# Performance work log

Hardware: AMD Instinct MI355X
Metric: run time of the kernel (lower is better)

## Reference

```python
import jax, jax.numpy as jnp
from jax import lax

D_MODEL = 2048
BATCH = 1
SEQ = 8192
DEPTH = 2

GRID_W = 64
CTX_LEN = 256
HEAD_DIM = 128
N_BRANCH = 4
BRANCH_W = D_MODEL // N_BRANCH
A_HEADS = BRANCH_W // HEAD_DIM
A_KV_HEADS = A_HEADS // 2
KV_W = A_KV_HEADS * HEAD_DIM
ROPE_THETA = 10000.0
ROPE_HALF = HEAD_DIM // 4
Q_BLOCK = 128
B_GROUPS = 4
B_GROUP_W = BRANCH_W // B_GROUPS
POOL_WINDOWS = (2, 4, 8, 16)
C_GROUPS = 4
C_GROUP_W = BRANCH_W // C_GROUPS
C_CHUNK = 128
D_HEADS = BRANCH_W // HEAD_DIM
NA_WIN_H = 8
NA_WIN_W = 16
FFN_HIDDEN = -(-(8 * D_MODEL) // (3 * 256)) * 256
EPS = 1e-6

A_Q0 = 0
A_K0 = A_Q0 + A_HEADS * HEAD_DIM
A_V0 = A_K0 + KV_W
A_END = A_V0 + KV_W
B0 = A_END
B_END = B0 + BRANCH_W
C_U0 = B_END
C_V0 = C_U0 + BRANCH_W
C_END = C_V0 + BRANCH_W
D_Q0 = C_END
D_K0 = D_Q0 + D_HEADS * HEAD_DIM
D_V0 = D_K0 + D_HEADS * HEAD_DIM
D_END = D_V0 + D_HEADS * HEAD_DIM
G0 = D_END
IN_COLS = G0 + N_BRANCH * D_MODEL


def _rms(x, g):
    xf = x.astype(jnp.float32)
    y = xf * lax.rsqrt(jnp.mean(xf * xf, axis=-1, keepdims=True) + EPS)
    return (y * g.astype(jnp.float32)).astype(x.dtype)


def _layernorm(x, g, b):
    xf = x.astype(jnp.float32)
    mu = jnp.mean(xf, axis=-1, keepdims=True)
    var = jnp.mean(jnp.square(xf - mu), axis=-1, keepdims=True)
    y = (xf - mu) * lax.rsqrt(var + EPS) * g.astype(jnp.float32) + b.astype(jnp.float32)
    return y.astype(x.dtype)


def _modulate(h, shift, scale):
    return h * (1.0 + scale) + shift


def _heads(a):
    return a.reshape(a.shape[:-1] + (-1, HEAD_DIM))


def _rope_tables(n):
    t = jnp.arange(n)
    row = (t // GRID_W).astype(jnp.float32)
    col = (t % GRID_W).astype(jnp.float32)
    inv = ROPE_THETA ** (-jnp.arange(ROPE_HALF, dtype=jnp.float32) / ROPE_HALF)
    ang = jnp.concatenate([row[:, None] * inv, col[:, None] * inv], axis=-1)
    return jnp.cos(ang), jnp.sin(ang)


def _apply_rope(x, cos, sin):
    b, n, h, d = x.shape
    xr = x.reshape(b, n, h, 2, 2, ROPE_HALF)
    x1, x2 = xr[..., 0, :], xr[..., 1, :]
    cs = cos.reshape(n, 2, ROPE_HALF)[None, :, None].astype(x.dtype)
    sn = sin.reshape(n, 2, ROPE_HALF)[None, :, None].astype(x.dtype)
    return jnp.stack([x1 * cs - x2 * sn, x2 * cs + x1 * sn], axis=-2).reshape(b, n, h, d)


def _block_attention(q, k, v):
    b, n, h, d = q.shape
    hkv = k.shape[2]
    g = h // hkv
    qb = q.reshape(b, n // Q_BLOCK, Q_BLOCK, hkv, g, d).transpose(1, 0, 2, 3, 4, 5)
    scale = d ** -0.5

    def one(qblk):
        s = jnp.einsum('bqkgd,bskd->bkgqs', qblk, k).astype(jnp.float32) * scale
        p = jax.nn.softmax(s, axis=-1).astype(v.dtype)
        return jnp.einsum('bkgqs,bskd->bqkgd', p, v)

    o = lax.map(one, qb)
    return o.transpose(1, 0, 2, 3, 4, 5).reshape(b, n, h * d)


def _pool_mix(p, w, scale):
    b, n, _ = p.shape
    pg = p.reshape(b, n, B_GROUPS, B_GROUP_W).astype(jnp.float32)
    cs = jnp.concatenate([jnp.zeros_like(pg[:, :1]), jnp.cumsum(pg, axis=1)], axis=1)
    t = jnp.arange(n)[:, None]
    half = jnp.array(POOL_WINDOWS, jnp.int32)[None, :] // 2
    lo = jnp.clip(t - half, 0, n)
    hi = jnp.clip(t + half, 0, n)
    gidx = jnp.arange(B_GROUPS)[None, :]
    win = cs[:, hi, gidx] - cs[:, lo, gidx]
    mean = win / (hi - lo).astype(jnp.float32)[None, :, :, None]
    dlt = (mean - pg).astype(p.dtype)
    y = jnp.einsum('bngc,gce->bnge', dlt, w).reshape(b, n, BRANCH_W)
    return y * scale


def _chunk_mlp(u, v, g, bn, ws, bs):
    b, n, _ = v.shape
    vn = _layernorm(v, g, bn).reshape(b, n // C_CHUNK, C_CHUNK, C_GROUPS, C_GROUP_W)
    mixed = jnp.einsum('gpq,bkqgc->bkpgc', ws, vn) + bs.T[None, None, :, :, None]
    return u * mixed.reshape(b, n, BRANCH_W)


def _neighbourhood_attention(q, k, v, k_ctx, v_ctx, rpb, rows):
    b, n, h, d = q.shape
    wh = min(NA_WIN_H, rows)
    qg = q.reshape(b, rows, GRID_W, h, d)
    kg = k.reshape(b, rows, GRID_W, h, d)
    vg = v.reshape(b, rows, GRID_W, h, d)
    r = jnp.arange(rows)
    r0 = jnp.clip(r - wh // 2, 0, rows - wh)
    dr_idx = r0[:, None] + jnp.arange(wh)[None, :] - r[:, None] + (NA_WIN_H - 1)
    cc = jnp.arange(GRID_W)
    c0 = jnp.clip(cc - NA_WIN_W // 2, 0, GRID_W - NA_WIN_W)
    col_idx = c0[:, None] + jnp.arange(NA_WIN_W)[None, :]
    dc_idx = col_idx - cc[:, None] + (NA_WIN_W - 1)
    rpb_cols = rpb[:, :, dc_idx]
    scale = d ** -0.5
    n_loc = wh * NA_WIN_W

    def one_row(args):
        q_row, start, dr = args
        k_rows = lax.dynamic_slice_in_dim(kg, start, wh, axis=1)
        v_rows = lax.dynamic_slice_in_dim(vg, start, wh, axis=1)
        k_win = k_rows[:, :, col_idx]
        v_win = v_rows[:, :, col_idx]
        bias = rpb_cols[:, dr].transpose(0, 2, 1, 3).astype(jnp.float32)
        s_loc = jnp.einsum('bchd,bicjhd->bhcij', q_row, k_win).astype(jnp.float32) * scale + bias
        s_ctx = jnp.einsum('bchd,blhd->bhcl', q_row, k_ctx).astype(jnp.float32) * scale
        s = jnp.concatenate([s_loc.reshape(b, h, GRID_W, n_loc), s_ctx], axis=-1)
        p = jax.nn.softmax(s, axis=-1).astype(v.dtype)
        p_loc = p[..., :n_loc].reshape(b, h, GRID_W, wh, NA_WIN_W)
        p_ctx = p[..., n_loc:]
        return (jnp.einsum('bhcij,bicjhd->bchd', p_loc, v_win)
                + jnp.einsum('bhcl,blhd->bchd', p_ctx, v_ctx))

    o = lax.map(one_row, (qg.transpose(1, 0, 2, 3, 4), r0, dr_idx))
    return o.transpose(1, 0, 2, 3, 4).reshape(b, n, h * d)


def _merge(outs, gate_logits, w_br, w_o):
    y = jnp.einsum('bnik,ikd->bnid', outs, w_br)
    gates = jax.nn.sigmoid(gate_logits.reshape(y.shape))
    return jnp.sum(gates * y, axis=2) @ w_o


def _swiglu(h, wg, wu, wd):
    return (jax.nn.silu(h @ wg) * (h @ wu)) @ wd


def setup_inputs(seed: int = 0) -> dict:
    key = jax.random.key(seed)
    ks = jax.random.split(key, 25)
    L, D = DEPTH, D_MODEL

    def nrm(k, shape, s):
        return jax.random.normal(k, shape, jnp.float32) * s

    def gain(k, shape):
        return 1.0 + 0.02 * jax.random.normal(k, shape, jnp.float32)

    return {
        'x': nrm(ks[0], (BATCH, SEQ, D), 1.0),
        'c': nrm(ks[1], (BATCH, D), 1.0),
        'ctx': nrm(ks[2], (BATCH, CTX_LEN, D), 1.0),
        'c_ctx': nrm(ks[3], (D,), 1.0),
        'ada_w': nrm(ks[4], (L, D, 6 * D), 0.5 * D ** -0.5),
        'ada_b': nrm(ks[5], (L, 6 * D), 0.01),
        'norm_pre_mix': gain(ks[6], (L, D)),
        'norm_post_mix': gain(ks[7], (L, D)),
        'norm_pre_ffn': gain(ks[8], (L, D)),
        'norm_post_ffn': gain(ks[9], (L, D)),
        'w_in': nrm(ks[10], (L, D, IN_COLS), D ** -0.5),
        'a_q_norm': gain(ks[11], (L, HEAD_DIM)),
        'a_k_norm': gain(ks[12], (L, HEAD_DIM)),
        'b_w': nrm(ks[13], (L, B_GROUPS, B_GROUP_W, B_GROUP_W), B_GROUP_W ** -0.5),
        'b_scale': gain(ks[14], (L, BRANCH_W)),
        'c_norm_g': gain(ks[15], (L, BRANCH_W)),
        'c_norm_b': nrm(ks[16], (L, BRANCH_W), 0.02),
        'c_ws': nrm(ks[17], (L, C_GROUPS, C_CHUNK, C_CHUNK), C_CHUNK ** -0.5),
        'c_bs': gain(ks[18], (L, C_GROUPS, C_CHUNK)),
        'd_rpb': nrm(ks[19], (L, D_HEADS, 2 * NA_WIN_H - 1, 2 * NA_WIN_W - 1), 0.1),
        'w_br': nrm(ks[20], (L, N_BRANCH, BRANCH_W, D), BRANCH_W ** -0.5),
        'w_o': nrm(ks[21], (L, D, D), D ** -0.5),
        'w_gate': nrm(ks[22], (L, D, FFN_HIDDEN), D ** -0.5),
        'w_up': nrm(ks[23], (L, D, FFN_HIDDEN), D ** -0.5),
        'w_down': nrm(ks[24], (L, FFN_HIDDEN, D), FFN_HIDDEN ** -0.5),
    }


def reference(x, c, ctx, c_ctx, ada_w, ada_b, norm_pre_mix, norm_post_mix, norm_pre_ffn,
              norm_post_ffn, w_in, a_q_norm, a_k_norm, b_w, b_scale, c_norm_g, c_norm_b,
              c_ws, c_bs, d_rpb, w_br, w_o, w_gate, w_up, w_down):
    n = x.shape[1]
    rows = n // GRID_W
    cos, sin = _rope_tables(n)
    xl, xc = x, ctx
    for layer in range(DEPTH):
        last = layer == DEPTH - 1
        w = w_in[layer]
        mod_l = (jax.nn.silu(c) @ ada_w[layer] + ada_b[layer])[:, None, :]
        mod_c = (jax.nn.silu(c_ctx) @ ada_w[layer] + ada_b[layer])[None, None, :]
        sh_l, sc_l, g_l, shf_l, scf_l, gf_l = jnp.split(mod_l, 6, axis=-1)
        sh_c, sc_c, g_c, shf_c, scf_c, gf_c = jnp.split(mod_c, 6, axis=-1)

        hl = _modulate(_rms(xl, norm_pre_mix[layer]), sh_l, sc_l)
        hc = _modulate(_rms(xc, norm_pre_mix[layer]), sh_c, sc_c)

        if last:
            pc_a = hc @ w[:, A_K0:A_END]
            pc_d = hc @ w[:, D_K0:D_END]
        else:
            pc = hc @ w
            pc_a = pc[..., A_K0:A_END]
            pc_d = pc[..., D_K0:D_END]
        ka_c = _rms(_heads(pc_a[..., :KV_W]), a_k_norm[layer])
        va_c = _heads(pc_a[..., KV_W:])
        kd_c = _heads(pc_d[..., :BRANCH_W])
        vd_c = _heads(pc_d[..., BRANCH_W:])

        pl = hl @ w
        qa = _apply_rope(_rms(_heads(pl[..., A_Q0:A_K0]), a_q_norm[layer]), cos, sin)
        ka = _apply_rope(_rms(_heads(pl[..., A_K0:A_V0]), a_k_norm[layer]), cos, sin)
        va = _heads(pl[..., A_V0:A_END])
# ... rest of the reference not shown
```

## Files before the change

### kernel.hip

```cpp
#include <hip/hip_runtime.h>
#include <hip/hip_cooperative_groups.h>
#include <cstdio>
#include <cstdint>
namespace cg = cooperative_groups;

#ifndef MK_COOP
#define MK_COOP 1
#endif

typedef unsigned short bf16_t;
typedef short bf16x8 __attribute__((ext_vector_type(8)));
typedef float f32x4 __attribute__((ext_vector_type(4)));
typedef unsigned u32x4 __attribute__((ext_vector_type(4)));
typedef unsigned u32x2 __attribute__((ext_vector_type(2)));

constexpr int DM = 2048, SEQ = 8192, CTXL = 256, MR = SEQ + CTXL, NIN = 12288, FF = 5632, HD = 128, GW = 64;
constexpr int A_Q0 = 0, A_K0 = 512, A_V0 = 768, B0 = 1024, C_U0 = 1536, C_V0 = 2048, D_Q0 = 2560, D_K0 = 3072, D_V0 = 3584, G0 = 4096;
constexpr float EPS = 1e-6f;
constexpr int NTHR = 512, NWAVE = 8;
constexpr int LDS_BYTES = 147456;

enum { I_X = 0, I_C, I_CTX, I_CCTX, I_ADAW, I_ADAB, I_NPRE_MIX, I_NPOST_MIX, I_NPRE_FFN, I_NPOST_FFN, I_WIN, I_AQN, I_AKN, I_BW, I_BSCALE,
       I_CNG, I_CNB, I_CWS, I_CBS, I_RPB, I_WBR, I_WO, I_WG, I_WU, I_WD, N_IN };

constexpr size_t MiB = 1u << 20;
constexpr size_t WS_CTL = 0, CTL_BYTES = 1 * MiB;
constexpr int CW_BAR = 4096;
constexpr size_t CTL_MOD = 256 * 1024;
constexpr size_t WS_W = 2 * MiB, WPL = 131 * MiB;
constexpr size_t W_IN = 0, W_BR = 48 * MiB, W_O = 56 * MiB, W_GU = 64 * MiB, W_D = 108 * MiB, W_B = 130 * MiB;
constexpr size_t WS_X = 264 * MiB;
constexpr size_t WS_XN = 330 * MiB;
constexpr size_t WS_PL = 363 * MiB;
constexpr size_t WS_H = WS_PL;
constexpr size_t WS_OUTS = 561 * MiB;
constexpr size_t WS_DLT = 594 * MiB;
constexpr size_t WS_MRG = 603 * MiB;
constexpr size_t WS_MRGB = 669 * MiB;
constexpr size_t WS_END = 702 * MiB;

struct Args { const float* in[N_IN]; float* out; unsigned char* ws; int ph_lo, ph_hi; };

__device__ __forceinline__ unsigned f2bf(float f) { unsigned u = __builtin_bit_cast(unsigned, f); return (u + 0x7fffu + ((u >> 16) & 1u)) >> 16; }
__device__ __forceinline__ unsigned pk2(float lo, float hi) { return f2bf(lo) | (f2bf(hi) << 16); }
__device__ __forceinline__ float bflo(unsigned w) { return __builtin_bit_cast(float, w << 16); }
__device__ __forceinline__ float bfhi(unsigned w) { return __builtin_bit_cast(float, w & 0xffff0000u); }
__device__ __forceinline__ float bf2f(bf16_t h) { return __builtin_bit_cast(float, (unsigned)h << 16); }
__device__ __forceinline__ float wave_sum(float v) {
#pragma unroll
    for (int o = 32; o >= 1; o >>= 1) v += __shfl_xor(v, o);
    return v;
}
__device__ __forceinline__ int otid() { int t = threadIdx.x; asm volatile("" : "+v"(t)); return t; }
__device__ __forceinline__ float sigmoidf_(float x) { return __builtin_amdgcn_rcpf(1.f + __expf(-x)); }
__device__ __forceinline__ float siluf_(float x) { return x * __builtin_amdgcn_rcpf(1.f + __expf(-x)); }

struct Unit { int pm, pn; };
struct Gemm { const bf16_t* A; const bf16_t* Bt; int lda, ldb, K; };
constexpr int NXCD = 8, WGM = 8;
struct StaticOrder {
    int nM, nN, nwg, G, c;
    __device__ void init(int M, int N, int G_, int c_) { nM = M / 256; nN = N / 256; nwg = nM * nN; G = G_; c = c_; }
    __device__ bool next(int i, Unit& u) const {
        const long L = (long)i * G + c; if (L >= nwg) return false;
        int wgid = (int)L; { const int q = nwg / NXCD, r = nwg % NXCD, xcd = wgid % NXCD, off = wgid / NXCD; wgid = (xcd < r ? xcd * (q + 1) : r * (q + 1) + (xcd - r) * q) + off; }
        const int nig = WGM * nN, gid = wgid / nig, fm = gid * WGM, gsz = (nM - fm) < WGM ? (nM - fm) : WGM;
        u.pm = fm + ((wgid % nig) % gsz); u.pn = (wgid % nig) / gsz; return true;
    }
    __device__ __forceinline__ void a_ready(const Unit&) const {}
    __device__ __forceinline__ void done(const Unit&) const {}
};
struct ListOrder {
    int j, n, nM, pn0;
    __device__ bool next(int i, Unit& u) const { if (i > 0 || j < 0 || j >= n) return false; u.pm = j % nM; u.pn = pn0 + j / nM; return true; }
    __device__ __forceinline__ void a_ready(const Unit&) const {}
    __device__ __forceinline__ void done(const Unit&) const {}
};
struct MergeOrder {
    StaticOrder base;
    __device__ bool next(int i, Unit& u) const { Unit t; if (!base.next(i >> 2, t)) return false; const int pass = i & 3; u.pm = pass * 33 + t.pm; u.pn = pass * 8 + t.pn; return true; }
    __device__ __forceinline__ void a_ready(const Unit&) const {}
    __device__ __forceinline__ void done(const Unit&) const {}
};

struct EpiIn {
    static constexpr bool PERM = true, AFTER_DRAIN = false, KHOOK = false;
    bf16_t* PL;
    __device__ __forceinline__ void operator()(const f32x4 (&acc)[2][2][4][2], const Unit& u, int wr, int wc, int fr, int fq) const {
        const bool gate = u.pn >= (G0 / 256);
#pragma unroll
        for (int ai = 0; ai < 2; ++ai)
#pragma unroll
            for (int m = 0; m < 4; ++m) {
                const int row = u.pm * 256 + ai * 128 + wr * 64 + m * 16 + fr;
#pragma unroll
                for (int bj = 0; bj < 2; ++bj) {
                    const int col = u.pn * 256 + bj * 128 + wc * 32 + 8 * fq;
                    f32x4 v0 = acc[ai][bj][m][0], v1 = acc[ai][bj][m][1];
                    if (gate) {
#pragma unroll
                        for (int e = 0; e < 4; ++e) { v0[e] = sigmoidf_(v0[e]); v1[e] = sigmoidf_(v1[e]); }
                    }
                    u32x4 w; w.x = pk2(v0[0], v0[1]); w.y = pk2(v0[2], v0[3]); w.z = pk2(v1[0], v1[1]); w.w = pk2(v1[2], v1[3]);
                    *(u32x4*)(PL + (size_t)row * NIN + col) = w;
                }
            }
    }
};
struct EpiScale {
    static constexpr bool PERM = true, AFTER_DRAIN = false, KHOOK = false;
    bf16_t* O; int ldc; const float* scale;
    __device__ __forceinline__ void operator()(const f32x4 (&acc)[2][2][4][2], const Unit& u, int wr, int wc, int fr, int fq) const {
#pragma unroll
        for (int bj = 0; bj < 2; ++bj) {
            const int col = u.pn * 256 + bj * 128 + wc * 32 + 8 * fq;
            const f32x4 s0 = *(const f32x4*)(scale + col), s1 = *(const f32x4*)(scale + col + 4);
#pragma unroll
            for (int ai = 0; ai < 2; ++ai)
#pragma unroll
                for (int m = 0; m < 4; ++m) {
                    const int row = u.pm * 256 + ai * 128 + wr * 64 + m * 16 + fr;
                    const f32x4 v0 = acc[ai][bj][m][0] * s0, v1 = acc[ai][bj][m][1] * s1;
                    u32x4 w; w.x = pk2(v0[0], v0[1]); w.y = pk2(v0[2], v0[3]); w.z = pk2(v1[0], v1[1]); w.w = pk2(v1[2], v1[3]);
                    *(u32x4*)(O + (size_t)row * ldc + col) = w;
                }
        }
    }
};
struct EpiMerge {
    static constexpr bool PERM = true, AFTER_DRAIN = false, KHOOK = true;
// ... 10 lines not shown
#pragma unroll
                for (int mm = 0; mm < 2; ++mm)
#pragma unroll
                    for (int bj = 0; bj < 2; ++bj) { const char* p = gp + (size_t)mm * 16 * NIN * 2 + bj * 256; ga[mm][bj] = *(const u32x4*)p; gb[mm][bj] = *(const u32x4*)(p + DM * 2); }
                __builtin_amdgcn_sched_barrier(0);
#pragma unroll
                for (int mm = 0; mm < 2; ++mm)
#pragma unroll
                    for (int bj = 0; bj < 2; ++bj) {
                        const u32x4 a_ = ga[mm][bj], b_ = gb[mm][bj];
                        f32x4& v0 = acc[ai][bj][mh * 2 + mm][0]; f32x4& v1 = acc[ai][bj][mh * 2 + mm][1];
                        v0[0] *= bflo(a_.x) * __builtin_amdgcn_rcpf(fmaxf(bflo(b_.x), 1e-30f)); v0[1] *= bfhi(a_.x) * __builtin_amdgcn_rcpf(fmaxf(bfhi(b_.x), 1e-30f));
                        v0[2] *= bflo(a_.y) * __builtin_amdgcn_rcpf(fmaxf(bflo(b_.y), 1e-30f)); v0[3] *= bfhi(a_.y) * __builtin_amdgcn_rcpf(fmaxf(bfhi(b_.y), 1e-30f));
                        v1[0] *= bflo(a_.z) * __builtin_amdgcn_rcpf(fmaxf(bflo(b_.z), 1e-30f)); v1[1] *= bfhi(a_.z) * __builtin_amdgcn_rcpf(fmaxf(bfhi(b_.z), 1e-30f));
                        v1[2] *= bflo(a_.w) * __builtin_amdgcn_rcpf(fmaxf(bflo(b_.w), 1e-30f)); v1[3] *= bfhi(a_.w) * __builtin_amdgcn_rcpf(fmaxf(bfhi(b_.w), 1e-30f));
                    }
                __builtin_amdgcn_sched_barrier(0);
            }
        asm volatile("s_waitcnt vmcnt(0)" ::: "memory");
    }
    __device__ __forceinline__ void operator()(const f32x4 (&acc)[2][2][4][2], const Unit& u, int wr, int wc, int fr, int fq) const {
#pragma unroll
        for (int ai = 0; ai < 2; ++ai)
#pragma unroll
            for (int m = 0; m < 4; ++m) {
                const int row = u.pm * 256 + ai * 128 + wr * 64 + m * 16 + fr;
#pragma unroll
                for (int bj = 0; bj < 2; ++bj) {
                    const int col = u.pn * 256 + bj * 128 + wc * 32 + 8 * fq;
                    const u32x4 gw = *(const u32x4*)(PL + (size_t)row * NIN + G0 + 3 * DM + col);
                    f32x4 v0 = acc[ai][bj][m][0], v1 = acc[ai][bj][m][1];
                    v0[0] *= bflo(gw.x); v0[1] *= bfhi(gw.x); v0[2] *= bflo(gw.y); v0[3] *= bfhi(gw.y);
                    v1[0] *= bflo(gw.z); v1[1] *= bfhi(gw.z); v1[2] *= bflo(gw.w); v1[3] *= bfhi(gw.w);
                    u32x4 w; w.x = pk2(v0[0], v0[1]); w.y = pk2(v0[2], v0[3]); w.z = pk2(v1[0], v1[1]); w.w = pk2(v1[2], v1[3]);
                    *(u32x4*)(MRGB + (size_t)row * DM + col) = w;
                }
            }
    }
};
struct EpiF32 {
    static constexpr bool PERM = true, AFTER_DRAIN = false, KHOOK = false;
    float* Y; int ldc;
    __device__ __forceinline__ void operator()(const f32x4 (&acc)[2][2][4][2], const Unit& u, int wr, int wc, int fr, int fq) const {
#pragma unroll
        for (int ai = 0; ai < 2; ++ai)
#pragma unroll
            for (int m = 0; m < 4; ++m) {
                const int row = u.pm * 256 + ai * 128 + wr * 64 + m * 16 + fr;
#pragma unroll
                for (int bj = 0; bj < 2; ++bj) {
                    const int col = u.pn * 256 + bj * 128 + wc * 32 + 8 * fq;
                    float* yp = Y + (size_t)row * ldc + col;
                    *(f32x4*)yp = acc[ai][bj][m][0]; *(f32x4*)(yp + 4) = acc[ai][bj][m][1];
                }
            }
    }
};
struct EpiSwiglu {
    static constexpr bool PERM = true, AFTER_DRAIN = false, KHOOK = false;
    bf16_t* H;
    __device__ __forceinline__ void operator()(const f32x4 (&acc)[2][2][4][2], const Unit& u, int wr, int wc, int fr, int fq) const {
#pragma unroll
        for (int ai = 0; ai < 2; ++ai)
#pragma unroll
            for (int m = 0; m < 4; ++m) {
                const int row = u.pm * 256 + ai * 128 + wr * 64 + m * 16 + fr;
                const int col = u.pn * 128 + wc * 32 + 8 * fq;
                f32x4 h0, h1;
#pragma unroll
                for (int e = 0; e < 4; ++e) { h0[e] = siluf_(acc[ai][0][m][0][e]) * acc[ai][1][m][0][e]; h1[e] = siluf_(acc[ai][0][m][1][e]) * acc[ai][1][m][1][e]; }
                u32x4 w; w.x = pk2(h0[0], h0[1]); w.y = pk2(h0[2], h0[3]); w.z = pk2(h1[0], h1[1]); w.w = pk2(h1[2], h1[3]);
                *(u32x4*)(H + (size_t)row * FF + col) = w;
            }
    }
};

#define PG8_LAS __attribute__((address_space(3)))
constexpr int BM = 256, BK = 64, HALF = 128, HTB = HALF * BK * 2, STAGE_BYTES = 8 * HTB;
__device__ __forceinline__ int lds_byte(int r, int c) { const int st = (r >> 4) * 2 + (c >> 5), rr = r & 15, cc = c & 31, ob = rr * 64 + cc * 2; return st * 1024 + (ob ^ (((ob >> 9) & 1) << 5)); }
__device__ __forceinline__ void stage_rc(int b, int& R, int& C) { const int st = b / 1024, sb = b % 1024, swz = sb ^ (((sb >> 9) & 1) << 5); R = (st >> 1) * 16 + swz / 64; C = (st & 1) * 32 + (swz % 64) / 2; }
__device__ __forceinline__ int perm32(int rho) { const int n = rho >> 4, i = rho & 15; return 8 * (i >> 2) + 4 * n + (i & 3); }
template <class Epi, class Sched, bool ALIGN_EPI = true, bool SP2 = true>
__device__ __forceinline__ void gemm_phase(PG8_LAS unsigned char* lds, const Gemm g, const Sched& S, const Epi& E) {
    const int tid = otid(), wid = __builtin_amdgcn_readfirstlane(tid >> 6), lane = tid & 63, wr = wid >> 2, wc = wid & 3, fr = lane & 15, fq = lane >> 4;
    const int K = g.K, nt = K / BK;
    unsigned voffA[2], voffB[2];
#pragma unroll
    for (int i = 0; i < 2; ++i) { int R, C; stage_rc(tid * 16 + i * 8192, R, C); const int Rb = Epi::PERM ? ((R & ~31) + perm32(R & 31)) : R;
        voffA[i] = (unsigned)(R * g.lda + C) * 2u; voffB[i] = (unsigned)(Rb * g.ldb + C) * 2u; }
    const size_t kstep = (size_t)(BK * 2);
    const size_t hstepA = (size_t)HALF * g.lda * 2, hstepB = (size_t)HALF * g.ldb * 2;
    const size_t tstepA = 2 * hstepA, tstepB = 2 * hstepB;
    const unsigned ldsw = (unsigned)wid * 1024u;
    const int aoff = lds_byte(wr * 64 + fr, fq * 8), boff = lds_byte(wc * 32 + fr, fq * 8);
#define PG8_SA(b, h) (((b) * 2 + (h)) * HTB)
#define PG8_SB(b, h) ((4 + (b) * 2 + (h)) * HTB)
#define PG8_STAGE(bufoff, gbase, voff) do { _Pragma("unroll") for (int _i = 0; _i < 2; ++_i) \
        __builtin_amdgcn_global_load_lds((const unsigned*)((const char*)(gbase) + (voff)[_i]), (PG8_LAS unsigned*)(lds + (bufoff) + ldsw + _i * 8192), 16, 0, 0); } while (0)
#define PG8_LDA(dst, b, h) do { _Pragma("unroll") for (int m = 0; m < 4; ++m) _Pragma("unroll") for (int k = 0; k < 2; ++k) dst[m][k] = *(const PG8_LAS bf16x8*)(lds + PG8_SA(b, h) + aoff + m * 2048 + k * 1024); } while (0)
#define PG8_LDB(dst, b, h) do { _Pragma("unroll") for (int n = 0; n < 2; ++n) _Pragma("unroll") for (int k = 0; k < 2; ++k) dst[n][k] = *(const PG8_LAS bf16x8*)(lds + PG8_SB(b, h) + boff + n * 2048 + k * 1024); } while (0)
#define PG8_MMA(ai, bj, At, Bt) do { __builtin_amdgcn_s_setprio(1); _Pragma("unroll") for (int m = 0; m < 4; ++m) _Pragma("unroll") for (int n = 0; n < 2; ++n) _Pragma("unroll") for (int k = 0; k < 2; ++k) \
        acc[ai][bj][m][n] = __builtin_amdgcn_mfma_f32_16x16x32_bf16(Bt[n][k], At[m][k], acc[ai][bj][m][n], 0, 0, 0); __builtin_amdgcn_s_setprio(0); } while (0)
#define PG8_WAIT_V(n) asm volatile("s_waitcnt vmcnt(" #n ")" ::: "memory")
#define PG8_WAIT_L(n) asm volatile("s_waitcnt lgkmcnt(" #n ")" ::: "memory")
#define PG8_BAR __builtin_amdgcn_s_barrier()
#define PG8_SCHED __builtin_amdgcn_sched_barrier(0)
// ... 60 lines not shown
            PG8_BAR; PG8_WAIT_L(0); PG8_MMA(1, 0, At, B0); PG8_BAR; PG8_SCHED;
            PG8_STAGE(PG8_SB(1, 1), b3 + hstepB, voffB);
            PG8_WAIT_V(6); PG8_BAR; PG8_MMA(1, 1, At, B1); PG8_BAR;
            }
        }
        if constexpr (ALIGN_EPI) { if (wr == 0) PG8_BAR; }
        if constexpr (!Epi::AFTER_DRAIN) { E(acc, cur, wr, wc, fr, fq); S.done(cur); }
        if (!has_next) break;
#pragma unroll
        for (int a = 0; a < 2; ++a)
#pragma unroll
            for (int b = 0; b < 2; ++b)
#pragma unroll
                for (int m = 0; m < 4; ++m)
#pragma unroll
                    for (int n = 0; n < 2; ++n) acc[a][b][m][n] = (f32x4){0.f, 0.f, 0.f, 0.f};
        cur = nxt; cA = nA; cB = nB; ++ui;
        if constexpr (ALIGN_EPI) { if (wr == 1) PG8_BAR; }
    }
    PG8_WAIT_V(0);
    if constexpr (!ALIGN_EPI) { if (wr == 0) PG8_BAR; }
    PG8_BAR;
    if constexpr (Epi::AFTER_DRAIN) { E.fused(acc, cur, wr, wc, fr, fq, lds, wid, lane); S.done(cur); }
#undef PG8_SA
#undef PG8_SB
#undef PG8_STAGE
#undef PG8_LDA
#undef PG8_LDB
#undef PG8_MMA
#undef PG8_WAIT_V
#undef PG8_WAIT_L
#undef PG8_BAR
#undef PG8_SCHED
}

__device__ __forceinline__ void tr_item(const float* src, int ldn, int k0, int n0, bf16_t* dst, int dld, int drow0, int dk0, float* scr, int lane) {
    const float* sp = src + (size_t)k0 * ldn + n0 + lane;
    float t[64];
#pragma unroll
    for (int i = 0; i < 64; ++i) t[i] = __builtin_nontemporal_load(sp + (size_t)i * ldn);
#pragma unroll
    for (int i = 0; i < 64; ++i) scr[i * 65 + lane] = t[i];
    __builtin_amdgcn_s_waitcnt(0); asm volatile("" ::: "memory");
    const int c = lane & 7;
#pragma unroll
    for (int j = 0; j < 8; ++j) {
        const int n = (lane >> 3) + 8 * j; const float* s = scr + (8 * c) * 65 + n;
        u32x4 o; o.x = pk2(s[0], s[65]); o.y = pk2(s[2 * 65], s[3 * 65]); o.z = pk2(s[4 * 65], s[5 * 65]); o.w = pk2(s[6 * 65], s[7 * 65]);
        *(u32x4*)(dst + (size_t)(drow0 + n) * dld + dk0 + 8 * c) = o;
    }
    __builtin_amdgcn_s_waitcnt(0); asm volatile("" ::: "memory");
}

__device__ __forceinline__ void convert_layer(const Args& a, unsigned char* lds, int l, int widx, int nw) {
    const int tid = otid(), wave = tid >> 6, lane = tid & 63;
    float* scr = (float*)(lds + wave * 16640);
    constexpr int I_IN = 32 * 192, I_BR = 4 * 8 * 32, I_O = 32 * 32, I_G = 32 * 88, I_D = 88 * 32, I_B = 16;
    constexpr int PLI = I_IN + I_BR + I_O + 2 * I_G + I_D + I_B;
    unsigned char* wb = a.ws + WS_W + (size_t)l * WPL;
    for (int it = widx; it < PLI; it += nw) {
        int r = it;
        if (r < I_IN) { const int kb = r / 192, nb = r % 192; tr_item(a.in[I_WIN] + (size_t)l * DM * NIN, NIN, kb * 64, nb * 64, (bf16_t*)(wb + W_IN), DM, nb * 64, kb * 64, scr, lane); continue; } r -= I_IN;
        if (r < I_BR) { const int i = r >> 8, rr = r & 255, kb = rr >> 5, nb = rr & 31;
            tr_item(a.in[I_WBR] + (size_t)(l * 4 + i) * 512 * DM, DM, kb * 64, nb * 64, (bf16_t*)(wb + W_BR), DM, nb * 64, i * 512 + kb * 64, scr, lane); continue; } r -= I_BR;
        if (r < I_O) { const int kb = r >> 5, nb = r & 31; tr_item(a.in[I_WO] + (size_t)l * DM * DM, DM, kb * 64, nb * 64, (bf16_t*)(wb + W_O), DM, nb * 64, kb * 64, scr, lane); continue; } r -= I_O;
        if (r < I_G) { const int kb = r / 88, nb = r % 88, n0 = nb * 64; tr_item(a.in[I_WG] + (size_t)l * DM * FF, FF, kb * 64, n0, (bf16_t*)(wb + W_GU), DM, (n0 >> 7) * 256 + (n0 & 127), kb * 64, scr, lane); continue; } r -= I_G;
        if (r < I_G) { const int kb = r / 88, nb = r % 88, n0 = nb * 64; tr_item(a.in[I_WU] + (size_t)l * DM * FF, FF, kb * 64, n0, (bf16_t*)(wb + W_GU), DM, (n0 >> 7) * 256 + 128 + (n0 & 127), kb * 64, scr, lane); continue; } r -= I_G;
        if (r < I_D) { const int kb = r >> 5, nb = r & 31; tr_item(a.in[I_WD] + (size_t)l * FF * DM, DM, kb * 64, nb * 64, (bf16_t*)(wb + W_D), FF, nb * 64, kb * 64, scr, lane); continue; } r -= I_D;
        { const int g = r >> 2, kb = (r >> 1) & 1, nb = r & 1;
          tr_item(a.in[I_BW] + (size_t)(l * 4 + g) * 128 * 128, 128, kb * 64, nb * 64, (bf16_t*)(wb + W_B), 512, g * 128 + nb * 64, g * 128 + kb * 64, scr, lane); }
    }
}
__device__ __forceinline__ void phase_prologue(const Args& a, unsigned char* lds, int vcu, int G) {
    const int tid = otid(), wave = tid >> 6;
    convert_layer(a, lds, 0, vcu * NWAVE + wave, G * NWAVE);
    for (int i = vcu * NTHR + tid; i < 2 * 32768; i += G * NTHR) {
        const int l = i >> 15, j = i & 32767, n = j >> 6, kc = j & 63;
        if ((n >> 7) != (kc >> 4)) *(u32x4*)((bf16_t*)(a.ws + WS_W + (size_t)l * WPL + W_B) + (size_t)n * 512 + kc * 8) = (u32x4){0u, 0u, 0u, 0u};
    }
    float* MOD = (float*)(a.ws + WS_CTL + CTL_MOD);
    for (int it = vcu; it < 768; it += G) {
        const int l = it / 384, r = it % 384, cb = r >> 6, kc = r & 63;
        const int col = cb * 2048 + tid * 4;
        f32x4 al = {0.f, 0.f, 0.f, 0.f}, ac = {0.f, 0.f, 0.f, 0.f};
        const float* wp = a.in[I_ADAW] + ((size_t)l * DM + kc * 32) * NIN + col;
#pragma unroll 8
        for (int k = 0; k < 32; ++k) {
            const float sl = siluf_(a.in[I_C][kc * 32 + k]), sc = siluf_(a.in[I_CCTX][kc * 32 + k]);
            const f32x4 w = *(const f32x4*)(wp + (size_t)k * NIN);
            al += sl * w; ac += sc * w;
        }
        if (kc == 0) { const f32x4 b = *(const f32x4*)(a.in[I_ADAB] + (size_t)l * NIN + col); al += b; ac += b; }
        float* ml = MOD + (size_t)(l * 2 + 0) * NIN + col; float* mc = MOD + (size_t)(l * 2 + 1) * NIN + col;
#pragma unroll
        for (int e = 0; e < 4; ++e) { unsafeAtomicAdd(ml + e, al[e]); unsafeAtomicAdd(mc + e, ac[e]); }
    }
}

template <int MODE>
__device__ __forceinline__ void phase_rows(const Args& a, int vcu, int G, int nrows, const float* gpost, const float* modcur, int gate_idx,
                                           const float* gnext, const float* modnext, int sh_idx) {
    const int tid = otid(), wave = tid >> 6, lane = tid & 63;
    const int gw = vcu * NWAVE + wave, NGW = G * NWAVE;
    float* X = (float*)(a.ws + WS_X); const float* Y = (const float*)(a.ws + WS_MRG); bf16_t* XN = (bf16_t*)(a.ws + WS_XN);
    for (int row = gw; row < nrows; row += NGW) {
        const int isctx = row >= SEQ ? 1 : 0;
        f32x4 x[8];
        if (MODE == 0) {
            const float* src = isctx ? a.in[I_CTX] + (size_t)(row - SEQ) * DM : a.in[I_X] + (size_t)row * DM;
#pragma unroll
            for (int j = 0; j < 8; ++j) x[j] = *(const f32x4*)(src + 4 * lane + 256 * j);
        } else {
            f32x4 y[8]; float ss = 0.f;
#pragma unroll
            for (int j = 0; j < 8; ++j) { x[j] = *(const f32x4*)(X + (size_t)row * DM + 4 * lane + 256 * j); y[j] = *(const f32x4*)(Y + (size_t)row * DM + 4 * lane + 256 * j);
                ss += (y[j][0] * y[j][0] + y[j][1] * y[j][1]) + (y[j][2] * y[j][2] + y[j][3] * y[j][3]); }
            const float rstd = 1.0f / sqrtf(wave_sum(ss) * (1.f / DM) + EPS);
            const float* gate = modcur + (size_t)isctx * NIN + gate_idx * DM;
#pragma unroll
            for (int j = 0; j < 8; ++j) { const int col = 4 * lane + 256 * j; const f32x4 gp = *(const f32x4*)(gpost + col), gt = *(const f32x4*)(gate + col);
                x[j] += gt * (y[j] * rstd * gp); }
        }
        if (MODE == 2) {
#pragma unroll
            for (int j = 0; j < 8; ++j) *(f32x4*)(a.out + (size_t)row * DM + 4 * lane + 256 * j) = x[j];
            continue;
        }
        float ss = 0.f;
#pragma unroll
        for (int j = 0; j < 8; ++j) { *(f32x4*)(X + (size_t)row * DM + 4 * lane + 256 * j) = x[j];
            ss += (x[j][0] * x[j][0] + x[j][1] * x[j][1]) + (x[j][2] * x[j][2] + x[j][3] * x[j][3]); }
        const float rstd = 1.0f / sqrtf(wave_sum(ss) * (1.f / DM) + EPS);
        const float* sh = modnext + (size_t)isctx * NIN + sh_idx * DM; const float* sc = sh + DM;
#pragma unroll
        for (int j = 0; j < 8; ++j) { const int col = 4 * lane + 256 * j; const f32x4 gn = *(const f32x4*)(gnext + col), s1 = *(const f32x4*)(sc + col), s0 = *(const f32x4*)(sh + col);
            const f32x4 h = (x[j] * rstd * gn) * (1.f + s1) + s0;
            u32x2 w; w.x = pk2(h[0], h[1]); w.y = pk2(h[2], h[3]); *(u32x2*)(XN + (size_t)row * DM + col) = w; }
    }
}

__device__ __forceinline__ void qk_prep_row(const Args& a, int layer, int row, int lane) {
    bf16_t* p = (bf16_t*)(a.ws + WS_PL) + (size_t)row * NIN;
    const int ax = lane >> 5, f = lane & 31, d1 = ax * 64 + f, d2 = d1 + 32;
    float cs = 1.f, sn = 0.f;
    if (row < SEQ) { const float pos = (float)(ax == 0 ? (row >> 6) : (row & 63)); const float inv = exp2f(-(float)f * (13.287712379549449f / 32.f)); const float ang = pos * inv; cs = cosf(ang); sn = sinf(ang); }
#pragma unroll
    for (int h = 0; h < 6; ++h) {
        const float* gn = (h < 4 ? a.in[I_AQN] : a.in[I_AKN]) + layer * HD;
        bf16_t* hp = p + h * HD;
        float x1 = bf2f(hp[d1]), x2 = bf2f(hp[d2]);
        const float rstd = 1.0f / sqrtf(wave_sum(x1 * x1 + x2 * x2) * (1.f / HD) + EPS);
        x1 = x1 * rstd * gn[d1]; x2 = x2 * rstd * gn[d2];
        hp[d1] = (bf16_t)f2bf(x1 * cs - x2 * sn); hp[d2] = (bf16_t)f2bf(x2 * cs + x1 * sn);
    }
}
__device__ __forceinline__ void dlt_row(const Args& a, int row, int lane) {
    const bf16_t* PL = (const bf16_t*)(a.ws + WS_PL); bf16_t* DLT = (bf16_t*)(a.ws + WS_DLT);
    const int base = row < SEQ ? 0 : SEQ, n = row < SEQ ? SEQ : CTXL, t = row - base, half = 1 << (lane >> 4);
    const int lo = max(t - half, 0), hi = min(t + half, n);
    float s[8];
#pragma unroll
    for (int e = 0; e < 8; ++e) s[e] = 0.f;
    u32x4 w[16];
#pragma unroll
    for (int i = 0; i < 16; ++i) { const int r = min(max(t - 8 + i, 0), n - 1); w[i] = *(const u32x4*)(PL + (size_t)(base + r) * NIN + B0 + lane * 8); }
#pragma unroll
    for (int i = 0; i < 16; ++i) { const int r = t - 8 + i; const float m = (r >= lo && r < hi) ? 1.f : 0.f;
        s[0] += m * bflo(w[i].x); s[1] += m * bfhi(w[i].x); s[2] += m * bflo(w[i].y); s[3] += m * bfhi(w[i].y); s[4] += m * bflo(w[i].z); s[5] += m * bfhi(w[i].z); s[6] += m * bflo(w[i].w); s[7] += m * bfhi(w[i].w); }
// ... 393 lines not shown
struct XcdBarrier {
    unsigned* bar; unsigned x;
    volatile __attribute__((address_space(3))) unsigned* st;
};

__device__ __forceinline__ XcdBarrier xcd_barrier_post(unsigned* bar, volatile __attribute__((address_space(3))) unsigned* st) {
    XcdBarrier b; b.bar = bar; b.x = xb_xcc_id(); b.st = st;
    if (threadIdx.x == 0) (void)xb_add(&bar[XB_XCNT(b.x)], 1u);
    return b;
}
__device__ __forceinline__ void xcd_barrier_complete(unsigned* bar, unsigned x, unsigned& nloc, unsigned& nx) {
    const unsigned G = gridDim.x * gridDim.y * gridDim.z;
    unsigned sum, cnt, mine, sp = 0u;
    for (;;) {
        sum = 0u; cnt = 0u; mine = 0u;
#pragma unroll
        for (unsigned j = 0; j < 16; ++j) { const unsigned c = xb_ld(&bar[XB_XCNT(j)]); sum += c; cnt += (c > 0u) ? 1u : 0u; mine = (j == x) ? c : mine; }
        if (sum == G) break;
        __builtin_amdgcn_s_sleep(1);
        if ((++sp & 255u) == 0u) { if (xb_ld(&bar[XB_TMO])) break; if (sp > XB_SPIN_CAP) { atomicAdd(&bar[XB_TMO], 1u); break; } }
    }
    nloc = mine > 0u ? mine : 1u; nx = cnt > 0u ? cnt : 1u;
}

__device__ __forceinline__ void xcd_barrier(const XcdBarrier& b) {
    asm volatile("s_waitcnt vmcnt(0)" ::: "memory");
    __syncthreads();
    if (threadIdx.x == 0) {
        unsigned* bar = b.bar;
        __builtin_amdgcn_s_waitcnt(0);
        unsigned nloc = b.st[0], nx = b.st[1];
        if (nloc == 0u) { xcd_barrier_complete(bar, b.x, nloc, nx); b.st[0] = nloc; b.st[1] = nx; }
        const unsigned old = xb_add(&bar[XB_XSUB(b.x)], 1u);
        const unsigned gen = old / nloc;
        if (old + 1u == (gen + 1u) * nloc) {
            __builtin_amdgcn_fence(__ATOMIC_RELEASE, "agent");
            asm volatile("s_waitcnt vmcnt(0)" ::: "memory");
            const unsigned og = xb_add(&bar[XB_TOP], 1u);
            const unsigned tg = og / nx;
            if (og + 1u == (tg + 1u) * nx) xb_add(&bar[XB_TOPGEN], 1u);
            else XB_SPIN(xb_ld(&bar[XB_TOPGEN]) == tg, bar);
            __builtin_amdgcn_fence(__ATOMIC_ACQUIRE, "agent");
            xb_add(&bar[XB_XGEN(b.x)], 1u);
            asm volatile("s_waitcnt vmcnt(0)" ::: "memory");
        } else {
            XB_SPIN(xb_ld(&bar[XB_XGEN(b.x)]) == gen, bar);
            __builtin_amdgcn_fence(__ATOMIC_ACQUIRE, "agent");
            asm volatile("s_waitcnt vmcnt(0)" ::: "memory");
        }
    }
    __syncthreads();
}

constexpr int NPHASE = 22;
__global__ void __launch_bounds__(NTHR, 2) fwd(Args a) {
    extern __shared__ __attribute__((aligned(16))) unsigned char lds[];
    const int G = gridDim.x, bx = blockIdx.x;
    const int vcu = (G % 8 == 0) ? (bx % 8) * (G / 8) + bx / 8 : bx;
    unsigned char* ws = a.ws;
    const float* MOD = (const float*)(ws + WS_CTL + CTL_MOD);
#if MK_COOP
    cg::grid_group grid = cg::this_grid();
    volatile __attribute__((address_space(3))) unsigned* MISC = (volatile __attribute__((address_space(3))) unsigned*)((__attribute__((address_space(3))) unsigned char*)lds + (LDS_BYTES - 64));
    if (threadIdx.x < 2) MISC[threadIdx.x] = 0u;
    __syncthreads();
    const XcdBarrier xbar = xcd_barrier_post((unsigned*)(ws + WS_CTL) + CW_BAR, MISC);
#define SEAM(p) do { if (lo <= (p) && (p) + 1 < hi) { if ((p) == 0) grid.sync(); else xcd_barrier(xbar); } } while (0)
#else
#define SEAM(p) do { } while (0)
#endif
    const int lo = a.ph_lo, hi = a.ph_hi;
#ifndef PHMASK
#define PHMASK 0xffffffu
#endif
#define IN(p) (lo <= (p) && (p) < hi && ((PHMASK >> ((p) < 2 ? (p) : 2 + ((p) - 2) % 10)) & 1u))
    if (IN(0)) { phase_prologue(a, lds, vcu, G); } SEAM(0);
    if (IN(1)) { phase_rows<0>(a, vcu, G, MR, nullptr, nullptr, 0, a.in[I_NPRE_MIX], MOD, 0); } SEAM(1);
    {
        constexpr int l = 0; constexpr bool last = (l == 1); const int pb = 2 + l * 10;
        unsigned char* wb = ws + WS_W + (size_t)l * WPL;
        const float* modl = MOD + (size_t)l * 2 * NIN;
        const int Mrows = last ? SEQ : MR;
        if (IN(pb + 0)) {
            Gemm g{(const bf16_t*)(ws + WS_XN), (const bf16_t*)(wb + W_IN), DM, DM, DM}; StaticOrder S; S.init(MR, NIN - 512, G, bx);
            EpiIn E{(bf16_t*)(ws + WS_PL)}; gemm_phase((PG8_LAS unsigned char*)lds, g, S, E);
        } SEAM(pb + 0);
        if (IN(pb + 1)) {
            phase_small(a, lds, vcu, G, l, last);
            Gemm g{(const bf16_t*)(ws + WS_XN), (const bf16_t*)(wb + W_IN), DM, DM, DM}; ListOrder S{vcu - 132, 2 * (Mrows / 256), Mrows / 256, 46};
            EpiIn E{(bf16_t*)(ws + WS_PL)}; gemm_phase((PG8_LAS unsigned char*)lds, g, S, E);
        } SEAM(pb + 1);
        if (IN(pb + 2)) { phase_attn_a(a, lds, vcu, G, last); } SEAM(pb + 2);
        if (IN(pb + 3)) {
            phase_combine_a(a, vcu, G);
            Gemm g{(const bf16_t*)(ws + WS_DLT), (const bf16_t*)(wb + W_B), 512, 512, 512}; StaticOrder S; S.init(Mrows, 512, G, bx);
            EpiScale E{(bf16_t*)(ws + WS_OUTS) + 512, DM, a.in[I_BSCALE] + l * 512}; gemm_phase((PG8_LAS unsigned char*)lds, g, S, E);
        } SEAM(pb + 3);
        if (IN(pb + 4)) {
            Gemm g{(const bf16_t*)(ws + WS_OUTS), (const bf16_t*)(wb + W_BR), DM, DM, DM}; StaticOrder S; S.init(Mrows, DM, G, bx);
            EpiMerge E{(const bf16_t*)(ws + WS_PL), (bf16_t*)(ws + WS_MRGB)}; gemm_phase((PG8_LAS unsigned char*)lds, g, S, E);
        } SEAM(pb + 4);
        if (IN(pb + 5)) {
            Gemm g{(const bf16_t*)(ws + WS_MRGB), (const bf16_t*)(wb + W_O), DM, DM, DM}; StaticOrder S; S.init(Mrows, DM, G, bx);
            EpiF32 E{(float*)(ws + WS_MRG), DM}; gemm_phase((PG8_LAS unsigned char*)lds, g, S, E);
        } SEAM(pb + 5);
        if (IN(pb + 6)) { phase_rows<1>(a, vcu, G, Mrows, a.in[I_NPOST_MIX] + l * DM, modl, 2, a.in[I_NPRE_FFN] + l * DM, modl, 3); } SEAM(pb + 6);
        if (IN(pb + 7)) {
            Gemm g{(const bf16_t*)(ws + WS_XN), (const bf16_t*)(wb + W_GU), DM, DM, DM}; StaticOrder S; S.init(Mrows, 2 * FF, G, bx);
            EpiSwiglu E{(bf16_t*)(ws + WS_H)}; gemm_phase((PG8_LAS unsigned char*)lds, g, S, E);
        } SEAM(pb + 7);
        if (IN(pb + 8)) {
            Gemm g{(const bf16_t*)(ws + WS_H), (const bf16_t*)(wb + W_D), FF, FF, FF}; StaticOrder S; S.init(Mrows, DM, G, bx);
            EpiF32 E{(float*)(ws + WS_MRG), DM}; gemm_phase((PG8_LAS unsigned char*)lds, g, S, E);
            if (bx >= 8) convert_layer(a, lds, 1, (bx - 8) * NWAVE + (otid() >> 6), (G - 8) * NWAVE);
        } SEAM(pb + 8);
        if (IN(pb + 9)) {
            if (!last) phase_rows<1>(a, vcu, G, MR, a.in[I_NPOST_FFN] + l * DM, modl, 5, a.in[I_NPRE_MIX] + (l + 1) * DM, MOD + (size_t)(l + 1) * 2 * NIN, 0);
            else phase_rows<2>(a, vcu, G, SEQ, a.in[I_NPOST_FFN] + l * DM, modl, 5, nullptr, nullptr, 0);
        }
        if (!last) SEAM(pb + 9);
        }
    {
        constexpr int l = 1; constexpr bool last = (l == 1); const int pb = 2 + l * 10;
        unsigned char* wb = ws + WS_W + (size_t)l * WPL;
        const float* modl = MOD + (size_t)l * 2 * NIN;
        const int Mrows = last ? SEQ : MR;
        if (IN(pb + 0)) {
            Gemm g{(const bf16_t*)(ws + WS_XN), (const bf16_t*)(wb + W_IN), DM, DM, DM}; StaticOrder S; S.init(MR, NIN - 512, G, bx);
            EpiIn E{(bf16_t*)(ws + WS_PL)}; gemm_phase((PG8_LAS unsigned char*)lds, g, S, E);
        } SEAM(pb + 0);
        if (IN(pb + 1)) {
            phase_small(a, lds, vcu, G, l, last);
            Gemm g{(const bf16_t*)(ws + WS_XN), (const bf16_t*)(wb + W_IN), DM, DM, DM}; ListOrder S{vcu - 132, 2 * (Mrows / 256), Mrows / 256, 46};
            EpiIn E{(bf16_t*)(ws + WS_PL)}; gemm_phase((PG8_LAS unsigned char*)lds, g, S, E);
        } SEAM(pb + 1);
        if (IN(pb + 2)) { phase_attn_a(a, lds, vcu, G, last); } SEAM(pb + 2);
        if (IN(pb + 3)) {
            phase_combine_a(a, vcu, G);
            Gemm g{(const bf16_t*)(ws + WS_DLT), (const bf16_t*)(wb + W_B), 512, 512, 512}; StaticOrder S; S.init(Mrows, 512, G, bx);
            EpiScale E{(bf16_t*)(ws + WS_OUTS) + 512, DM, a.in[I_BSCALE] + l * 512}; gemm_phase((PG8_LAS unsigned char*)lds, g, S, E);
        } SEAM(pb + 3);
        if (IN(pb + 4)) {
            Gemm g{(const bf16_t*)(ws + WS_OUTS), (const bf16_t*)(wb + W_BR), DM, DM, DM}; StaticOrder S; S.init(Mrows, DM, G, bx);
            EpiMerge E{(const bf16_t*)(ws + WS_PL), (bf16_t*)(ws + WS_MRGB)}; gemm_phase((PG8_LAS unsigned char*)lds, g, S, E);
        } SEAM(pb + 4);
        if (IN(pb + 5)) {
            Gemm g{(const bf16_t*)(ws + WS_MRGB), (const bf16_t*)(wb + W_O), DM, DM, DM}; StaticOrder S; S.init(Mrows, DM, G, bx);
            EpiF32 E{(float*)(ws + WS_MRG), DM}; gemm_phase((PG8_LAS unsigned char*)lds, g, S, E);
        } SEAM(pb + 5);
        if (IN(pb + 6)) { phase_rows<1>(a, vcu, G, Mrows, a.in[I_NPOST_MIX] + l * DM, modl, 2, a.in[I_NPRE_FFN] + l * DM, modl, 3); } SEAM(pb + 6);
        if (IN(pb + 7)) {
            Gemm g{(const bf16_t*)(ws + WS_XN), (const bf16_t*)(wb + W_GU), DM, DM, DM}; StaticOrder S; S.init(Mrows, 2 * FF, G, bx);
            EpiSwiglu E{(bf16_t*)(ws + WS_H)}; gemm_phase((PG8_LAS unsigned char*)lds, g, S, E);
        } SEAM(pb + 7);
        if (IN(pb + 8)) {
            Gemm g{(const bf16_t*)(ws + WS_H), (const bf16_t*)(wb + W_D), FF, FF, FF}; StaticOrder S; S.init(Mrows, DM, G, bx);
            EpiF32 E{(float*)(ws + WS_MRG), DM}; gemm_phase((PG8_LAS unsigned char*)lds, g, S, E);
        } SEAM(pb + 8);
        if (IN(pb + 9)) {
            if (!last) phase_rows<1>(a, vcu, G, MR, a.in[I_NPOST_FFN] + l * DM, modl, 5, a.in[I_NPRE_MIX] + (l + 1) * DM, MOD + (size_t)(l + 1) * 2 * NIN, 0);
            else phase_rows<2>(a, vcu, G, SEQ, a.in[I_NPOST_FFN] + l * DM, modl, 5, nullptr, nullptr, 0);
        }
        if (!last) SEAM(pb + 9);
        }
#undef IN
#undef SEAM
}

extern "C" void kernel_launch(void* const* d_in, const int* in_sizes, int n_in, void* d_out, int out_size, void* d_ws, size_t ws_size, hipStream_t stream) {
    static int grid = 0;
// ... 29 lines not shown
```

Before: 3.131 ms.

## Split-K the context-row tile of W_O and W_down GEMMs, spread weight conversion

The 256 context rows of the output-projection and FFN down-projection GEMMs are no longer handled as one M-tile. They are split four ways along K across 32 workgroups, each writing a partial f32 result into a scratch buffer that the following row-norm phase sums. This targets the tail imbalance where the extra context tile lengthens the GEMM phase. The layer-1 weight conversion is also spread across three phases (W_O, gate/up, down) instead of being done only after the down GEMM. An atomic epilogue and a zeroing helper are added but never used.

New measurement: 3.065 ms. 1.02x faster.

```diff
diff --git a/kernel.hip b/kernel.hip
--- a/kernel.hip
+++ b/kernel.hip
@@ -76,6 +76,12 @@
     __device__ __forceinline__ void a_ready(const Unit&) const {}
     __device__ __forceinline__ void done(const Unit&) const {}
 };
+struct CtxSplitOrder {
+    int j;
+    __device__ bool next(int i, Unit& u) const { if (i > 0 || j < 0 || j >= 32) return false; u.pm = 32; u.pn = j & 7; return true; }
+    __device__ __forceinline__ void a_ready(const Unit&) const {}
+    __device__ __forceinline__ void done(const Unit&) const {}
+};
 struct MergeOrder {
     StaticOrder base;
     __device__ bool next(int i, Unit& u) const { Unit t; if (!base.next(i >> 2, t)) return false; const int pass = i & 3; u.pm = pass * 33 + t.pm; u.pn = pass * 8 + t.pn; return true; }
@@ -192,6 +198,24 @@
                     const int col = u.pn * 256 + bj * 128 + wc * 32 + 8 * fq;
                     float* yp = Y + (size_t)row * ldc + col;
                     *(f32x4*)yp = acc[ai][bj][m][0]; *(f32x4*)(yp + 4) = acc[ai][bj][m][1];
+                }
+            }
+    }
+};
+struct EpiAtomicF32 {
+    static constexpr bool PERM = true, AFTER_DRAIN = false, KHOOK = false;
+    float* Y; int ldc;
+    __device__ __forceinline__ void operator()(const f32x4 (&acc)[2][2][4][2], const Unit& u, int wr, int wc, int fr, int fq) const {
+#pragma unroll
+        for (int ai = 0; ai < 2; ++ai)
+#pragma unroll
+            for (int m = 0; m < 4; ++m) {
+                const int row = u.pm * 256 + ai * 128 + wr * 64 + m * 16 + fr;
+#pragma unroll
+                for (int bj = 0; bj < 2; ++bj) {
+                    float* yp = Y + (size_t)row * ldc + u.pn * 256 + bj * 128 + wc * 32 + 8 * fq;
+#pragma unroll
+                    for (int e = 0; e < 4; ++e) { unsafeAtomicAdd(yp + e, acc[ai][bj][m][0][e]); unsafeAtomicAdd(yp + 4 + e, acc[ai][bj][m][1][e]); }
                 }
             }
     }
@@ -358,13 +382,14 @@
     __builtin_amdgcn_s_waitcnt(0); asm volatile("" ::: "memory");
 }
 
-__device__ __forceinline__ void convert_layer(const Args& a, unsigned char* lds, int l, int widx, int nw) {
+__device__ __forceinline__ void convert_layer(const Args& a, unsigned char* lds, int l, int widx, int nw, int it_lo = 0, int it_hi = 1 << 30) {
     const int tid = otid(), wave = tid >> 6, lane = tid & 63;
     float* scr = (float*)(lds + wave * 16640);
     constexpr int I_IN = 32 * 192, I_BR = 4 * 8 * 32, I_O = 32 * 32, I_G = 32 * 88, I_D = 88 * 32, I_B = 16;
     constexpr int PLI = I_IN + I_BR + I_O + 2 * I_G + I_D + I_B;
     unsigned char* wb = a.ws + WS_W + (size_t)l * WPL;
-    for (int it = widx; it < PLI; it += nw) {
+    if (it_hi > PLI) it_hi = PLI;
+    for (int it = it_lo + widx; it < it_hi; it += nw) {
         int r = it;
         if (r < I_IN) { const int kb = r / 192, nb = r % 192; tr_item(a.in[I_WIN] + (size_t)l * DM * NIN, NIN, kb * 64, nb * 64, (bf16_t*)(wb + W_IN), DM, nb * 64, kb * 64, scr, lane); continue; } r -= I_IN;
         if (r < I_BR) { const int i = r >> 8, rr = r & 255, kb = rr >> 5, nb = rr & 31;
@@ -405,7 +430,7 @@
 
 template <int MODE>
 __device__ __forceinline__ void phase_rows(const Args& a, int vcu, int G, int nrows, const float* gpost, const float* modcur, int gate_idx,
-                                           const float* gnext, const float* modnext, int sh_idx) {
+                                           const float* gnext, const float* modnext, int sh_idx, const float* ypart = nullptr) {
     const int tid = otid(), wave = tid >> 6, lane = tid & 63;
     const int gw = vcu * NWAVE + wave, NGW = G * NWAVE;
     float* X = (float*)(a.ws + WS_X); const float* Y = (const float*)(a.ws + WS_MRG); bf16_t* XN = (bf16_t*)(a.ws + WS_XN);
@@ -419,7 +444,10 @@
         } else {
             f32x4 y[8]; float ss = 0.f;
 #pragma unroll
-            for (int j = 0; j < 8; ++j) { x[j] = *(const f32x4*)(X + (size_t)row * DM + 4 * lane + 256 * j); y[j] = *(const f32x4*)(Y + (size_t)row * DM + 4 * lane + 256 * j);
+            for (int j = 0; j < 8; ++j) { x[j] = *(const f32x4*)(X + (size_t)row * DM + 4 * lane + 256 * j);
+                if (ypart && isctx) { const float* yp = ypart + (size_t)(row - SEQ) * DM + 4 * lane + 256 * j;
+                    y[j] = (*(const f32x4*)yp + *(const f32x4*)(yp + (size_t)CTXL * DM)) + (*(const f32x4*)(yp + (size_t)2 * CTXL * DM) + *(const f32x4*)(yp + (size_t)3 * CTXL * DM)); }
+                else y[j] = *(const f32x4*)(Y + (size_t)row * DM + 4 * lane + 256 * j);
                 ss += (y[j][0] * y[j][0] + y[j][1] * y[j][1]) + (y[j][2] * y[j][2] + y[j][3] * y[j][3]); }
             const float rstd = 1.0f / sqrtf(wave_sum(ss) * (1.f / DM) + EPS);
             const float* gate = modcur + (size_t)isctx * NIN + gate_idx * DM;
@@ -919,7 +947,12 @@
     __syncthreads();
 }
 
+__device__ __forceinline__ void zero_y_ctx(unsigned char* ws, int vcu, int G) {
+    f32x4* y4 = (f32x4*)((float*)(ws + WS_MRG) + (size_t)SEQ * DM);
+    for (int i = vcu * NTHR + otid(); i < CTXL * DM / 4; i += G * NTHR) y4[i] = (f32x4){0.f, 0.f, 0.f, 0.f};
+}
 constexpr int NPHASE = 22;
+constexpr int CV_A = 2500, CV_B = 7000;
 __global__ void __launch_bounds__(NTHR, 2) fwd(Args a) {
     extern __shared__ __attribute__((aligned(16))) unsigned char lds[];
     const int G = gridDim.x, bx = blockIdx.x;
@@ -968,21 +1001,29 @@
             EpiMerge E{(const bf16_t*)(ws + WS_PL), (bf16_t*)(ws + WS_MRGB)}; gemm_phase((PG8_LAS unsigned char*)lds, g, S, E);
         } SEAM(pb + 4);
         if (IN(pb + 5)) {
-            Gemm g{(const bf16_t*)(ws + WS_MRGB), (const bf16_t*)(wb + W_O), DM, DM, DM}; StaticOrder S; S.init(Mrows, DM, G, bx);
+            Gemm g{(const bf16_t*)(ws + WS_MRGB), (const bf16_t*)(wb + W_O), DM, DM, DM}; StaticOrder S; S.init(SEQ, DM, G, bx);
             EpiF32 E{(float*)(ws + WS_MRG), DM}; gemm_phase((PG8_LAS unsigned char*)lds, g, S, E);
+            { const int kq = bx >> 3;
+              Gemm g2{(const bf16_t*)(ws + WS_MRGB) + kq * 512, (const bf16_t*)(wb + W_O) + kq * 512, DM, DM, 512}; CtxSplitOrder S2{bx};
+              EpiF32 E2{(float*)(ws + WS_DLT) + (size_t)kq * CTXL * DM - (size_t)SEQ * DM, DM}; gemm_phase((PG8_LAS unsigned char*)lds, g2, S2, E2); }
+            if (bx >= 32) convert_layer(a, lds, 1, (bx - 32) * NWAVE + (otid() >> 6), (G - 32) * NWAVE, 0, CV_A);
         } SEAM(pb + 5);
-        if (IN(pb + 6)) { phase_rows<1>(a, vcu, G, Mrows, a.in[I_NPOST_MIX] + l * DM, modl, 2, a.in[I_NPRE_FFN] + l * DM, modl, 3); } SEAM(pb + 6);
+        if (IN(pb + 6)) { phase_rows<1>(a, vcu, G, Mrows, a.in[I_NPOST_MIX] + l * DM, modl, 2, a.in[I_NPRE_FFN] + l * DM, modl, 3, (const float*)(ws + WS_DLT)); } SEAM(pb + 6);
         if (IN(pb + 7)) {
             Gemm g{(const bf16_t*)(ws + WS_XN), (const bf16_t*)(wb + W_GU), DM, DM, DM}; StaticOrder S; S.init(Mrows, 2 * FF, G, bx);
             EpiSwiglu E{(bf16_t*)(ws + WS_H)}; gemm_phase((PG8_LAS unsigned char*)lds, g, S, E);
+            if (bx >= 172) convert_layer(a, lds, 1, (bx - 172) * NWAVE + (otid() >> 6), (G - 172) * NWAVE, CV_A, CV_B);
         } SEAM(pb + 7);
         if (IN(pb + 8)) {
-            Gemm g{(const bf16_t*)(ws + WS_H), (const bf16_t*)(wb + W_D), FF, FF, FF}; StaticOrder S; S.init(Mrows, DM, G, bx);
+            Gemm g{(const bf16_t*)(ws + WS_H), (const bf16_t*)(wb + W_D), FF, FF, FF}; StaticOrder S; S.init(SEQ, DM, G, bx);
             EpiF32 E{(float*)(ws + WS_MRG), DM}; gemm_phase((PG8_LAS unsigned char*)lds, g, S, E);
-            if (bx >= 8) convert_layer(a, lds, 1, (bx - 8) * NWAVE + (otid() >> 6), (G - 8) * NWAVE);
+            { const int kq = bx >> 3;
+              Gemm g2{(const bf16_t*)(ws + WS_H) + kq * 1408, (const bf16_t*)(wb + W_D) + kq * 1408, FF, FF, 1408}; CtxSplitOrder S2{bx};
+              EpiF32 E2{(float*)(ws + WS_DLT) + (size_t)kq * CTXL * DM - (size_t)SEQ * DM, DM}; gemm_phase((PG8_LAS unsigned char*)lds, g2, S2, E2); }
+            if (bx >= 32) convert_layer(a, lds, 1, (bx - 32) * NWAVE + (otid() >> 6), (G - 32) * NWAVE, CV_B, 1 << 30);
         } SEAM(pb + 8);
         if (IN(pb + 9)) {
-            if (!last) phase_rows<1>(a, vcu, G, MR, a.in[I_NPOST_FFN] + l * DM, modl, 5, a.in[I_NPRE_MIX] + (l + 1) * DM, MOD + (size_t)(l + 1) * 2 * NIN, 0);
+            if (!last) phase_rows<1>(a, vcu, G, MR, a.in[I_NPOST_FFN] + l * DM, modl, 5, a.in[I_NPRE_MIX] + (l + 1) * DM, MOD + (size_t)(l + 1) * 2 * NIN, 0, (const float*)(ws + WS_DLT));
             else phase_rows<2>(a, vcu, G, SEQ, a.in[I_NPOST_FFN] + l * DM, modl, 5, nullptr, nullptr, 0);
         }
         if (!last) SEAM(pb + 9);
```
